# Optimization experiments

Measured on AMD Instinct MI355X. Metric: run time of the kernel, lower is better.

Reference implementation:

```python
"""One inference step (DEPTH layers) of a hybrid causal decoder trunk serving a prompt group and a sample group.

Layer (pre-RMSNorm, plain residual adds):
  xn = rmsnorm(h)
  one combined input projection xn @ w_in -> [GLU pair for mixer A (2*C_A) | u,v for mixer B (2*C_B) | branch gates (2*D_MODEL)]
  mixer A (Conformer conv module): GLU -> causal depthwise conv (width 31) -> LayerNorm over channels -> swish -> pointwise C_A->D_MODEL
  mixer B (chunked gMLP spatial gating): gelu -> u, v halves; u * (W_s[h] LN(v) + b[h]) over 128-position chunks, W_s lower-triangular per head group; -> pointwise C_B->D_MODEL
  merge: sigmoid(gate_A) * y_A + sigmoid(gate_B) * y_B, then one output projection D_MODEL->D_MODEL
  h = h + merge
  channel mixer (ConvFFN): up-projection to [a | b] (2*D_FF), causal depthwise conv (width 3) on a, gelu(conv(a)) * b, down-projection
  h = h + ffn
Final RMSNorm.

Inputs:
  x_prompt        (BATCH, SEQ, D_MODEL)            positions 0..SEQ-1
  x_sample        (DEC_BATCH, DEC_SEQ, D_MODEL)    positions PAST_LEN..PAST_LEN+DEC_SEQ-1
  state_conv_a    (DEPTH, DEC_BATCH, CONV_A_W-1, C_A)   last 30 GLU rows (mixer A conv input)
  state_ffn_conv  (DEPTH, DEC_BATCH, CONV_F_W-1, D_FF)  last 2 up-projected gate rows (ConvFFN conv input)
  weights with leading DEPTH axis (final norm gain: (D_MODEL,))
Outputs (tuple):
  y_prompt              (BATCH, SEQ, D_MODEL)
  y_sample              (DEC_BATCH, DEC_SEQ, D_MODEL)
  new_conv_a_prompt     (DEPTH, BATCH, CONV_A_W-1, C_A)
  new_conv_a_sample     (DEPTH, DEC_BATCH, CONV_A_W-1, C_A)
  new_chunk_v_sample    (DEPTH, DEC_BATCH, DEC_SEQ, C_B)   normalised v rows of the chunk opened at PAST_LEN
  new_ffn_conv_prompt   (DEPTH, BATCH, CONV_F_W-1, D_FF)
  new_ffn_conv_sample   (DEPTH, DEC_BATCH, CONV_F_W-1, D_FF)
"""
import jax, jax.numpy as jnp
from jax import lax

D_MODEL = 1024
BATCH = 8
SEQ = 2048
DEPTH = 1
DEC_BATCH = 128
DEC_SEQ = 4

C_A = D_MODEL
C_B = D_MODEL
CONV_A_W = 31
CHUNK = 128
H_B = 8
HD_B = C_B // H_B
D_FF = ((8 * D_MODEL // 3 + 127) // 128) * 128
CONV_F_W = 3
EPS = 1e-6
N_IN = 2 * C_A + 2 * C_B + 2 * D_MODEL


def _rmsnorm(x, g):
    xf = x.astype(jnp.float32)
    y = xf * lax.rsqrt(jnp.mean(xf * xf, axis=-1, keepdims=True) + EPS)
    return (y * g.astype(jnp.float32)).astype(x.dtype)


def _layernorm(x, g, b):
    xf = x.astype(jnp.float32)
    mu = jnp.mean(xf, axis=-1, keepdims=True)
    xc = xf - mu
    var = jnp.mean(xc * xc, axis=-1, keepdims=True)
    y = xc * lax.rsqrt(var + EPS) * g.astype(jnp.float32) + b.astype(jnp.float32)
    return y.astype(x.dtype)


def _causal_dwconv(x_full, w, b):
    c = x_full.shape[-1]
    out = lax.conv_general_dilated(
        x_full, w[:, None, :].astype(x_full.dtype), window_strides=(1,), padding='VALID',
        dimension_numbers=('NWC', 'WIO', 'NWC'), feature_group_count=c)
    return out + b.astype(out.dtype)


def _chunk_spatial_mix(v, w_s, b_s):
    n, t, c = v.shape
    L = min(t, CHUNK)
    t_pad = -(-t // L) * L
    if t_pad != t:
        v = jnp.pad(v, ((0, 0), (0, t_pad - t), (0, 0)))
    nc = t_pad // L
    vh = v.reshape(n, nc, L, H_B, HD_B)
    mask = jnp.tril(jnp.ones((L, L), dtype=bool))
    w = jnp.where(mask[None], w_s[:, :L, :L], 0.0).astype(v.dtype)
    bias = jnp.transpose(b_s[:, :L])[None, None, :, :, None].astype(v.dtype)
    s = jnp.einsum('hts,ncshd->ncthd', w, vh) + bias
    return s.reshape(n, t_pad, c)[:, :t]


def _token_mixers(xn, conv_prev, w_in, dw_a, b_dw_a, ln_a_g, ln_a_b, w_a_out,
                  ln_b_g, ln_b_b, w_s, b_s, w_b_out, w_out):
    proj = xn @ w_in.astype(xn.dtype)
    pa, pb, pg = jnp.split(proj, [2 * C_A, 2 * C_A + 2 * C_B], axis=-1)
    a_val, a_gate = jnp.split(pa, 2, axis=-1)
    glu = a_val * jax.nn.sigmoid(a_gate)
    glu_full = jnp.concatenate([conv_prev.astype(glu.dtype), glu], axis=1)
    conv_new = glu_full[:, -(CONV_A_W - 1):]
    ca = _causal_dwconv(glu_full, dw_a, b_dw_a)
    y_a = jax.nn.silu(_layernorm(ca, ln_a_g, ln_a_b)) @ w_a_out.astype(xn.dtype)
    z = jax.nn.gelu(pb, approximate=False)
    u, v = jnp.split(z, 2, axis=-1)
    v_n = _layernorm(v, ln_b_g, ln_b_b)
    y_b = (u * _chunk_spatial_mix(v_n, w_s, b_s)) @ w_b_out.astype(xn.dtype)
    g_a, g_b = jnp.split(jax.nn.sigmoid(pg), 2, axis=-1)
    out = (g_a * y_a + g_b * y_b) @ w_out.astype(xn.dtype)
    return out, conv_new, v_n


def _conv_ffn(xn, ffn_prev, w_up, dw_f, b_dw_f, w_down):
    h = xn @ w_up.astype(xn.dtype)
    a, b = jnp.split(h, 2, axis=-1)
    a_full = jnp.concatenate([ffn_prev.astype(a.dtype), a], axis=1)
    ffn_new = a_full[:, -(CONV_F_W - 1):]
    ac = _causal_dwconv(a_full, dw_f, b_dw_f)
    return (jax.nn.gelu(ac, approximate=False) * b) @ w_down.astype(xn.dtype), ffn_new


def setup_inputs(seed: int = 0) -> dict:
    key = jax.random.key(seed)
    ks = jax.random.split(key, 24)
    f32 = jnp.float32
    nrm = lambda k, shape, s: jax.random.normal(k, shape, f32) * s
    return {
        "x_prompt": nrm(ks[0], (BATCH, SEQ, D_MODEL), 1.0),
        "x_sample": nrm(ks[1], (DEC_BATCH, DEC_SEQ, D_MODEL), 1.0),
        "state_conv_a": nrm(ks[2], (DEPTH, DEC_BATCH, CONV_A_W - 1, C_A), 0.5),
        "state_ffn_conv": nrm(ks[3], (DEPTH, DEC_BATCH, CONV_F_W - 1, D_FF), 1.0),
        "g_mix": 1.0 + nrm(ks[4], (DEPTH, D_MODEL), 0.02),
        "w_in": nrm(ks[5], (DEPTH, D_MODEL, N_IN), D_MODEL ** -0.5),
        "dw_a": nrm(ks[6], (DEPTH, CONV_A_W, C_A), CONV_A_W ** -0.5),
        "b_dw_a": nrm(ks[7], (DEPTH, C_A), 0.01),
        "ln_a_g": 1.0 + nrm(ks[8], (DEPTH, C_A), 0.02),
        "ln_a_b": nrm(ks[9], (DEPTH, C_A), 0.01),
        "w_a_out": nrm(ks[10], (DEPTH, C_A, D_MODEL), C_A ** -0.5),
        "ln_b_g": 1.0 + nrm(ks[11], (DEPTH, C_B), 0.02),
        "ln_b_b": nrm(ks[12], (DEPTH, C_B), 0.01),
        "w_s": nrm(ks[13], (DEPTH, H_B, CHUNK, CHUNK), CHUNK ** -0.5),
        "b_s": 1.0 + nrm(ks[14], (DEPTH, H_B, CHUNK), 0.01),
        "w_b_out": nrm(ks[15], (DEPTH, C_B, D_MODEL), C_B ** -0.5),
        "w_out": nrm(ks[16], (DEPTH, D_MODEL, D_MODEL), D_MODEL ** -0.5),
        "g_ffn": 1.0 + nrm(ks[17], (DEPTH, D_MODEL), 0.02),
        "w_up": nrm(ks[18], (DEPTH, D_MODEL, 2 * D_FF), D_MODEL ** -0.5),
        "dw_f": nrm(ks[19], (DEPTH, CONV_F_W, D_FF), CONV_F_W ** -0.5),
        "b_dw_f": nrm(ks[20], (DEPTH, D_FF), 0.01),
        "w_down": nrm(ks[21], (DEPTH, D_FF, D_MODEL), D_FF ** -0.5),
        "g_final": 1.0 + nrm(ks[22], (D_MODEL,), 0.02),
    }


def reference(x_prompt, x_sample, state_conv_a, state_ffn_conv, g_mix, w_in, dw_a, b_dw_a,
              ln_a_g, ln_a_b, w_a_out, ln_b_g, ln_b_b, w_s, b_s, w_b_out, w_out,
              g_ffn, w_up, dw_f, b_dw_f, w_down, g_final):
    hp, hs = x_prompt, x_sample
    nb = x_prompt.shape[0]
    conv_p_list, conv_s_list, v_s_list, ffn_p_list, ffn_s_list = [], [], [], [], []
    for l in range(DEPTH):
        mix_w = (w_in[l], dw_a[l], b_dw_a[l], ln_a_g[l], ln_a_b[l], w_a_out[l],
                 ln_b_g[l], ln_b_b[l], w_s[l], b_s[l], w_b_out[l], w_out[l])
        ffn_w = (w_up[l], dw_f[l], b_dw_f[l], w_down[l])
        zero_conv = jnp.zeros((nb, CONV_A_W - 1, C_A), hp.dtype)
        zero_ffn = jnp.zeros((nb, CONV_F_W - 1, D_FF), hp.dtype)
        mp, conv_p, _ = _token_mixers(_rmsnorm(hp, g_mix[l]), zero_conv, *mix_w)
        hp = hp + mp
        fp, ffn_p = _conv_ffn(_rmsnorm(hp, g_ffn[l]), zero_ffn, *ffn_w)
        hp = hp + fp
        ms, conv_s, v_s = _token_mixers(_rmsnorm(hs, g_mix[l]), state_conv_a[l], *mix_w)
        hs = hs + ms
        fs, ffn_s = _conv_ffn(_rmsnorm(hs, g_ffn[l]), state_ffn_conv[l], *ffn_w)
        hs = hs + fs
        conv_p_list.append(conv_p)
        conv_s_list.append(conv_s)
        v_s_list.append(v_s)
        ffn_p_list.append(ffn_p)
        ffn_s_list.append(ffn_s)
    y_prompt = _rmsnorm(hp, g_final)
    y_sample = _rmsnorm(hs, g_final)
    new_conv_a_prompt = jnp.stack(conv_p_list, axis=0)
    new_conv_a_sample = jnp.stack(conv_s_list, axis=0)
    new_chunk_v_sample = jnp.stack(v_s_list, axis=0)
    new_ffn_conv_prompt = jnp.stack(ffn_p_list, axis=0)
    new_ffn_conv_sample = jnp.stack(ffn_s_list, axis=0)
    return (y_prompt, y_sample, new_conv_a_prompt, new_conv_a_sample, new_chunk_v_sample,
            new_ffn_conv_prompt, new_ffn_conv_sample)
```

## Files before the change

### kernel.hip

```cpp
#include <hip/hip_runtime.h>
#include <hip/hip_cooperative_groups.h>
#include <cstdio>
#include <cstdint>
namespace cg = cooperative_groups;
namespace pg8 {
#define PG8_LAS __attribute__((address_space(3)))
typedef unsigned short bf16_t;
typedef short bf16x8 __attribute__((ext_vector_type(8)));
typedef float f32x4 __attribute__((ext_vector_type(4)));
typedef unsigned u32x4 __attribute__((ext_vector_type(4)));
constexpr int BM = 256, BK = 64, HALF = 128, HTB = HALF * BK * 2  , STAGE_BYTES = 8 * HTB, NXCD = 8, WGM = 8;

__host__ __device__ __forceinline__ int lds_byte(int r, int c) { const int st = (r >> 4) * 2 + (c >> 5), rr = r & 15, cc = c & 31, ob = rr * 64 + cc * 2; return st * 1024 + (ob ^ (((ob >> 9) & 1) << 5)); }
__host__ __device__ __forceinline__ void stage_rc(int b, int& R, int& C) { const int st = b / 1024, sb = b % 1024, swz = sb ^ (((sb >> 9) & 1) << 5); R = (st >> 1) * 16 + swz / 64; C = (st & 1) * 32 + (swz % 64) / 2; }
__host__ __device__ __forceinline__ int perm32(int rho) { const int n = rho >> 4, i = rho & 15; return 8 * (i >> 2) + 4 * n + (i & 3); }

struct Unit { int pm, pn; };
struct Gemm { const bf16_t* A; const bf16_t* Bt; int M, N, K, lda; };

struct StaticOrder {
    int nM, nN, nwg, G, c;
    __host__ __device__ void init(int M, int N, int G_, int c_) { nM = M / BM; nN = N / BM; nwg = nM * nN; G = G_; c = c_; }
    __host__ __device__ bool next(int i, Unit& u) const {
        const long L = (long)i * G + c; if (L >= nwg) return false;
// ... 67 lines not shown
                for (int bj = 0; bj < 2; ++bj) { const int col = col0 + bj * HALF;
                    const u32x4 g = *(const u32x4*)(GG + row * 2048 + MODE * 1024 + col);
                    f32x4 v0 = acc[ai][bj][m][0], v1 = acc[ai][bj][m][1];
                    v0 = v0 * (f32x4){bf_lo(g.x), bf_hi(g.x), bf_lo(g.y), bf_hi(g.y)}; v1 = v1 * (f32x4){bf_lo(g.z), bf_hi(g.z), bf_lo(g.w), bf_hi(g.w)};
                    if (MODE == 1) { const u32x4 p = *(const u32x4*)(MG + row * 1024 + col);
                        v0 = v0 + (f32x4){bf_lo(p.x), bf_hi(p.x), bf_lo(p.y), bf_hi(p.y)}; v1 = v1 + (f32x4){bf_lo(p.z), bf_hi(p.z), bf_lo(p.w), bf_hi(p.w)}; }
                    u32x4 w; w.x = cvt_pk_bf16(v0[0], v0[1]); w.y = cvt_pk_bf16(v0[2], v0[3]); w.z = cvt_pk_bf16(v1[0], v1[1]); w.w = cvt_pk_bf16(v1[2], v1[3]);
                    *(u32x4*)(MG + row * 1024 + col) = w; }
                asm volatile("" ::: "memory"); }
    }
};
template <bool RB16> struct EpiRes {
    static constexpr bool PERM = false, AFTER_DRAIN = false;
    const float* R; const bf16_t* RB; float* Y; bf16_t* YB; float* ss;
    __device__ __forceinline__ void operator()(const f32x4 (&acc)[2][2][4][2], const Unit& u, int wr, int wc, int fr, int fq) const {
        const int row0 = u.pm * BM + wr * 64 + fr, col0 = u.pn * BM + wc * 32 + 4 * fq;
#pragma unroll
        for (int ai = 0; ai < 2; ++ai)
#pragma unroll
            for (int m = 0; m < 4; ++m) { const size_t row = (size_t)(row0 + ai * HALF + m * 16); float s = 0.f;
#pragma unroll
                for (int bj = 0; bj < 2; ++bj)
#pragma unroll
                    for (int n = 0; n < 2; ++n) { const size_t off = row * 1024 + col0 + bj * HALF + n * 16;
                        f32x4 h;
                        if (RB16) { const u32x2 p = *(const u32x2*)(RB + off); h = (f32x4){bf_lo(p.x), bf_hi(p.x), bf_lo(p.y), bf_hi(p.y)} + acc[ai][bj][m][n]; *(f32x4*)(Y + off) = h; }
                        else { h = *(const f32x4*)(R + off) + acc[ai][bj][m][n]; u32x2 w; w.x = cvt_pk_bf16(h[0], h[1]); w.y = cvt_pk_bf16(h[2], h[3]); *(u32x2*)(YB + off) = w; }
                        s += (h[0] * h[0] + h[1] * h[1]) + (h[2] * h[2] + h[3] * h[3]); }
                s += __shfl_xor(s, 16); s += __shfl_xor(s, 32);
                if (fq == 0) atomicAdd(ss + row, s);
                asm volatile("" ::: "memory"); }
    }
};
struct EpiUp {
    static constexpr bool PERM = true, AFTER_DRAIN = false;
    bf16_t* AB; const float* ss; int ldc;
    __device__ __forceinline__ void operator()(const f32x4 (&acc)[2][2][4][2], const Unit& u, int wr, int wc, int fr, int fq) const {
        const int row0 = u.pm * BM + wr * 64 + fr, col0 = u.pn * BM + wc * 32 + 8 * fq;
#pragma unroll
        for (int ai = 0; ai < 2; ++ai)
#pragma unroll
            for (int m = 0; m < 4; ++m) { const size_t row = (size_t)(row0 + ai * HALF + m * 16);
                const float rs = __builtin_amdgcn_rsqf(ss[row] * (1.0f / 1024.0f) + 1e-6f);
#pragma unroll
                for (int bj = 0; bj < 2; ++bj) { const f32x4 v0 = acc[ai][bj][m][0] * rs, v1 = acc[ai][bj][m][1] * rs;
                    u32x4 w; w.x = cvt_pk_bf16(v0[0], v0[1]); w.y = cvt_pk_bf16(v0[2], v0[3]); w.z = cvt_pk_bf16(v1[0], v1[1]); w.w = cvt_pk_bf16(v1[2], v1[3]);
                    *(u32x4*)(AB + row * ldc + col0 + bj * HALF) = w; } }
    }
};
template <class Epi, class Sched, bool ALIGN_EPI = false, bool SP2 = false>
__device__ __forceinline__ void gemm_phase(PG8_LAS unsigned char* lds, const Gemm g, const Sched& S, const Epi& E) {
    int tid_ = threadIdx.x; asm volatile("" : "+v"(tid_));
    const int tid = tid_, wid = __builtin_amdgcn_readfirstlane(tid >> 6), lane = tid & 63, wr = wid >> 2, wc = wid & 3, fr = lane & 15, fq = lane >> 4;
    const int K = g.K, nt = K / BK;
    unsigned voffA[2], voffB[2];
#pragma unroll
    for (int i = 0; i < 2; ++i) { int R, C; stage_rc(tid * 16 + i * 8192, R, C); const int Rb = Epi::PERM ? ((R & ~31) + perm32(R & 31)) : R;
        voffA[i] = (unsigned)(R * g.lda + C) * 2u; voffB[i] = (unsigned)(Rb * K + C) * 2u; }
    const size_t kstep = (size_t)(BK * 2);
    const size_t hA = (size_t)HALF * g.lda * 2, hB = (size_t)HALF * K * 2;
    const size_t tA = 2 * hA, tB = 2 * hB;
    const unsigned ldsw = (unsigned)wid * 1024u;
    const int aoff = lds_byte(wr * 64 + fr, fq * 8), boff = lds_byte(wc * 32 + fr, fq * 8);
#define PG8_SA(b, h) (((b) * 2 + (h)) * HTB)
#define PG8_SB(b, h) ((4 + (b) * 2 + (h)) * HTB)
#define PG8_STAGE(bufoff, gbase, voff) do { _Pragma("unroll") for (int _i = 0; _i < 2; ++_i) \
        __builtin_amdgcn_global_load_lds((const unsigned*)((const char*)(gbase) + (voff)[_i]), (PG8_LAS unsigned*)(lds + (bufoff) + ldsw + _i * 8192), 16, 0, 0); } while (0)
#define PG8_LDA(dst, b, h) do { _Pragma("unroll") for (int m = 0; m < 4; ++m) _Pragma("unroll") for (int k = 0; k < 2; ++k) dst[m][k] = *(const PG8_LAS bf16x8*)(lds + PG8_SA(b, h) + aoff + m * 2048 + k * 1024); } while (0)
#define PG8_LDB(dst, b, h) do { _Pragma("unroll") for (int n = 0; n < 2; ++n) _Pragma("unroll") for (int k = 0; k < 2; ++k) dst[n][k] = *(const PG8_LAS bf16x8*)(lds + PG8_SB(b, h) + boff + n * 2048 + k * 1024); } while (0)
#define PG8_MMA(ai, bj, At, Bt) do { __builtin_amdgcn_s_setprio(1); _Pragma("unroll") for (int m = 0; m < 4; ++m) _Pragma("unroll") for (int n = 0; n < 2; ++n) _Pragma("unroll") for (int k = 0; k < 2; ++k) \
        acc[ai][bj][m][n] = __builtin_amdgcn_mfma_f32_16x16x32_bf16(Bt[n][k], At[m][k], acc[ai][bj][m][n], 0, 0, 0); __builtin_amdgcn_s_setprio(0); } while (0)
#define PG8_WAIT_V(n) asm volatile("s_waitcnt vmcnt(" #n ")" ::: "memory")
#define PG8_WAIT_L(n) asm volatile("s_waitcnt lgkmcnt(" #n ")" ::: "memory")
#define PG8_BAR __builtin_amdgcn_s_barrier()
#define PG8_SCHED __builtin_amdgcn_sched_barrier(0)
    Unit cur, nxt; int ui = 0;
    if (!S.next(0, cur)) return;
    f32x4 acc[2][2][4][2];
#pragma unroll
    for (int a = 0; a < 2; ++a)
// ... 68 lines not shown
#pragma unroll
                    for (int n = 0; n < 2; ++n) acc[a][b][m][n] = (f32x4){0.f, 0.f, 0.f, 0.f};
        cur = nxt; cA = nA; cB = nB; ++ui;
        if constexpr (ALIGN_EPI) { if (wr == 1) PG8_BAR; }
    }
    PG8_WAIT_V(0);
    if constexpr (!ALIGN_EPI) { if (wr == 0) PG8_BAR; }
    PG8_BAR;
    if constexpr (Epi::AFTER_DRAIN) { E.fused(acc, cur, wr, wc, fr, fq, lds, wid, lane); S.done(cur); }
#undef PG8_SA
#undef PG8_SB
#undef PG8_STAGE
#undef PG8_LDA
#undef PG8_LDB
#undef PG8_MMA
#undef PG8_WAIT_V
#undef PG8_WAIT_L
#undef PG8_BAR
#undef PG8_SCHED
}
}

constexpr int DM = 1024, NBP = 8, SEQ = 2048, NBS = 128, TS = 4, MP = NBP * SEQ, MS = NBS * TS, MT = MP + MS;
constexpr int NIN = 6144, DFF = 2816, NUP = 2 * DFF, CAW = 31, HB = 8;
constexpr float EPS = 1e-6f;
constexpr int NWAVES = 8, NTHR = 512;
constexpr size_t O_Y = 0, O_CAP = (size_t)MT * DM, O_CAS = O_CAP + (size_t)NBP * 30 * DM, O_VS = O_CAS + (size_t)NBS * 30 * DM, O_FP = O_VS + (size_t)MS * DM, O_FS = O_FP + (size_t)NBP * 2 * DFF, O_END = O_FS + (size_t)NBS * 2 * DFF;
constexpr size_t MiB = 1u << 20;
constexpr size_t WS_SS1 = 0, WS_SS2 = 128 * 1024, WS_BAR = 512 * 1024;
constexpr size_t WS_WUP = 1 * MiB, WS_WDN = 12 * MiB, WS_WIN = 18 * MiB, WS_WA = 30 * MiB, WS_WB = 32 * MiB, WS_WO = 34 * MiB;
constexpr size_t WS_XN = 36 * MiB;
constexpr size_t WS_GLU = 69 * MiB, WS_UV = 102 * MiB, WS_GG = 168 * MiB;
constexpr size_t WS_MG = WS_GLU;
constexpr size_t WS_AB = WS_GLU;
constexpr size_t WS_END = WS_AB + (size_t)MT * NUP * 2;
static_assert(WS_END <= 256 * MiB && WS_GG + (size_t)MT * 2048 * 2 <= 256 * MiB, "d_ws map");
constexpr int LDS_BYTES = 147456;

#define LAS __attribute__((address_space(3)))
typedef unsigned short bf16;
typedef unsigned v4u __attribute__((ext_vector_type(4)));
typedef unsigned v2u __attribute__((ext_vector_type(2)));
typedef float f32x4 __attribute__((ext_vector_type(4)));
typedef float f32x2 __attribute__((ext_vector_type(2)));
typedef short bf16x8 __attribute__((ext_vector_type(8)));
#define LDS_WAIT() asm volatile("s_waitcnt lgkmcnt(0)" ::: "memory")
__device__ __forceinline__ unsigned f2bf(float f) { unsigned u = __builtin_bit_cast(unsigned, f); return (u + 0x7fffu + ((u >> 16) & 1u)) >> 16; }
__device__ __forceinline__ unsigned pk2(float lo, float hi) { return f2bf(lo) | (f2bf(hi) << 16); }
__device__ __forceinline__ float blo(unsigned u) { return __uint_as_float(u << 16); }
__device__ __forceinline__ float bhi(unsigned u) { return __uint_as_float(u & 0xffff0000u); }
__device__ __forceinline__ float sigmf(float x) { return __builtin_amdgcn_rcpf(1.0f + __builtin_amdgcn_exp2f(x * -1.44269504089f)); }
__device__ __forceinline__ float wave_sum(float v) {
#pragma unroll
    for (int o = 1; o < 64; o <<= 1) v += __shfl_xor(v, o);
    return v;
}

struct Args { const float* in[23]; float* out; unsigned char* ws; };
struct Frame { LAS unsigned char* lds; int tid, lane, wave, vcu, G; };
__device__ __forceinline__ Frame phase_frame(const Frame& F0) { Frame F = F0; int t = F0.tid; asm volatile("" : "+v"(t)); F.tid = t; F.lane = t & 63; return F; }

#define XB_TMO      128
#define XB_XCNT(j)  (256  + 64 * (j))
#define XB_XSUB(j)  (1280 + 64 * (j))
#define XB_XGEN(j)  (2304 + 64 * (j))
#define XB_TOP      3328
#define XB_TOPGEN   3392
#define XCD_BAR_WORDS 3456
#define XB_SPIN_CAP (1u << 18)
// ... 34 lines not shown
    if (threadIdx.x == 0) {
        unsigned* bar = b.bar;
        __builtin_amdgcn_s_waitcnt(0);
        unsigned nloc = b.st[0], nx = b.st[1];
        if (nloc == 0u) { xcd_barrier_complete(bar, b.x, nloc, nx); b.st[0] = nloc; b.st[1] = nx; }
        const unsigned old = xb_add(&bar[XB_XSUB(b.x)], 1u);
        const unsigned gen = old / nloc;
        if (old + 1u == (gen + 1u) * nloc) {
            __builtin_amdgcn_fence(__ATOMIC_RELEASE, "agent");
            asm volatile("s_waitcnt vmcnt(0)" ::: "memory");
            const unsigned og = xb_add(&bar[XB_TOP], 1u);
            const unsigned tg = og / nx;
            if (og + 1u == (tg + 1u) * nx) xb_add(&bar[XB_TOPGEN], 1u);
            else XB_SPIN(xb_ld(&bar[XB_TOPGEN]) == tg, bar);
            __builtin_amdgcn_fence(__ATOMIC_ACQUIRE, "agent");
            xb_add(&bar[XB_XGEN(b.x)], 1u);
            asm volatile("s_waitcnt vmcnt(0)" ::: "memory");
        } else {
            XB_SPIN(xb_ld(&bar[XB_XGEN(b.x)]) == gen, bar);
            __builtin_amdgcn_fence(__ATOMIC_ACQUIRE, "agent");
            asm volatile("s_waitcnt vmcnt(0)" ::: "memory");
        }
    }
    __syncthreads();
}

__device__ __forceinline__ void p0_transpose_item(const float* W, int K, int N, bf16* WT, int mode, const float* kscale, LAS float* scr, int item, int lane) {
    const int nblk = N / 32, kb = item / nblk, nb = item % nblk, k0 = 64 * kb, n0 = 32 * nb;
#pragma unroll 8
    for (int i = 0; i < 32; ++i) { const int kk = 2 * i + (lane >> 5); float v = W[(size_t)(k0 + kk) * N + n0 + (lane & 31)]; if (kscale) v *= kscale[k0 + kk]; scr[kk * 33 + (lane & 31)] = v; }
    LDS_WAIT(); asm volatile("" ::: "memory");
    int n0m = n0;
    if (mode == 1 && n0 < 2048) { const int half = n0 >= 1024 ? 1 : 0, ch = n0 - 1024 * half; n0m = 256 * (ch >> 7) + 128 * half + (ch & 127); }
    const int c = lane & 7;
#pragma unroll
    for (int j = 0; j < 4; ++j) { const int n = (lane >> 3) + 8 * j; const LAS float* s = scr + (8 * c) * 33 + n;
        v4u o; o.x = pk2(s[0 * 33], s[1 * 33]); o.y = pk2(s[2 * 33], s[3 * 33]); o.z = pk2(s[4 * 33], s[5 * 33]); o.w = pk2(s[6 * 33], s[7 * 33]);
        *(v4u*)(WT + (size_t)(n0m + n) * K + k0 + 8 * c) = o; }
    LDS_WAIT(); asm volatile("" ::: "memory");
}
__device__ __forceinline__ void rms_row_to_bf16(const float* xrow, const float* g, bf16* orow, int lane) {
    const f32x4* xr = (const f32x4*)xrow + lane; const f32x4* gr = (const f32x4*)g + lane;
    f32x4 v[4]; float s = 0.f;
#pragma unroll
    for (int j = 0; j < 4; ++j) { v[j] = xr[64 * j]; s += (v[j].x * v[j].x + v[j].y * v[j].y) + (v[j].z * v[j].z + v[j].w * v[j].w); }
    const float rstd = 1.0f / sqrtf(wave_sum(s) * (1.f / DM) + EPS);
    unsigned long long* o8 = (unsigned long long*)orow + lane;
#pragma unroll
    for (int j = 0; j < 4; ++j) { const f32x4 gg = gr[64 * j]; o8[64 * j] = (unsigned long long)pk2(v[j].x * rstd * gg.x, v[j].y * rstd * gg.y) | ((unsigned long long)pk2(v[j].z * rstd * gg.z, v[j].w * rstd * gg.w) << 32); }
}
__device__ __forceinline__ void p0_prologue(const Frame& F0, const Args& a) {
    const Frame F = phase_frame(F0);
    unsigned char* ws = a.ws;
    LAS float* scr = (LAS float*)(F.lds + F.wave * 16384);
    const int gw = F.vcu * NWAVES + F.wave, NGW = F.G * NWAVES;
    constexpr int I_IN = (DM / 64) * (NIN / 32), I_SQ = (DM / 64) * (DM / 32), I_UP = (DM / 64) * (NUP / 32), I_DN = (DFF / 64) * (DM / 32);
    constexpr int NITEMS = I_IN + 3 * I_SQ + I_UP + I_DN;
    for (int it = gw; it < NITEMS; it += NGW) {
        int r = it;
        if (r < I_IN) { p0_transpose_item(a.in[5], DM, NIN, (bf16*)(ws + WS_WIN), 1, nullptr, scr, r, F.lane); continue; } r -= I_IN;
        if (r < I_SQ) { p0_transpose_item(a.in[10], DM, DM, (bf16*)(ws + WS_WA), 0, nullptr, scr, r, F.lane); continue; } r -= I_SQ;
        if (r < I_SQ) { p0_transpose_item(a.in[15], DM, DM, (bf16*)(ws + WS_WB), 0, nullptr, scr, r, F.lane); continue; } r -= I_SQ;
        if (r < I_SQ) { p0_transpose_item(a.in[16], DM, DM, (bf16*)(ws + WS_WO), 0, nullptr, scr, r, F.lane); continue; } r -= I_SQ;
        if (r < I_UP) { p0_transpose_item(a.in[18], DM, NUP, (bf16*)(ws + WS_WUP), 0, a.in[17], scr, r, F.lane); continue; } r -= I_UP;
        p0_transpose_item(a.in[21], DFF, DM, (bf16*)(ws + WS_WDN), 0, nullptr, scr, r, F.lane);
    }
    bf16* XN = (bf16*)(ws + WS_XN);
    for (int m = gw; m < MT; m += NGW) {
        const float* xr = m < MP ? a.in[0] + (size_t)m * DM : a.in[1] + (size_t)(m - MP) * DM;
        rms_row_to_bf16(xr, a.in[4], XN + (size_t)m * DM, F.lane);
    }
    float* ss = (float*)(ws + WS_SS1);
    for (int i = F.vcu * NTHR + F.tid; i < (int)(2 * WS_SS2 / 4); i += F.G * NTHR) ss[i] = 0.f;

}

__device__ __forceinline__ void ln_silu_row(const LAS float* src, bf16* dst, const float* g, const float* bt, int lane) {
    f32x4 v[4]; float s = 0.f;
#pragma unroll
    for (int j = 0; j < 4; ++j) { v[j] = *(const LAS f32x4*)(src + 4 * lane + 256 * j); s += (v[j].x + v[j].y) + (v[j].z + v[j].w); }
    const float mean = wave_sum(s) * (1.f / DM); float s2 = 0.f;
#pragma unroll
    for (int j = 0; j < 4; ++j) { v[j] = v[j] - mean; s2 += (v[j].x * v[j].x + v[j].y * v[j].y) + (v[j].z * v[j].z + v[j].w * v[j].w); }
    const float rstd = 1.0f / sqrtf(wave_sum(s2) * (1.f / DM) + EPS);
#pragma unroll
    for (int j = 0; j < 4; ++j) { const f32x4 gg = *(const f32x4*)(g + 4 * lane + 256 * j), bb = *(const f32x4*)(bt + 4 * lane + 256 * j);
        f32x4 y = v[j] * rstd * gg + bb; y = (f32x4){y.x * sigmf(y.x), y.y * sigmf(y.y), y.z * sigmf(y.z), y.w * sigmf(y.w)};
        v2u w; w.x = pk2(y.x, y.y); w.y = pk2(y.z, y.w); *(v2u*)(dst + 4 * lane + 256 * j) = w; }
}
__device__ __forceinline__ void convA_prompt(const Frame& F0, const Args& a, const unsigned* G32, bf16* ACTA, size_t grow0, bool has_hist, float* capout) {
    const Frame F = phase_frame(F0);
    const int c0 = 2 * F.tid;
    LAS float* CB = (LAS float*)F.lds;
    const float* dw = a.in[6];
    f32x2 w[CAW];
#pragma unroll
    for (int k = 0; k < CAW; ++k) w[k] = *(const f32x2*)(dw + k * DM + c0);
// ... 126 lines not shown
            *(v2u*)up = o;
        }
        __syncthreads();
    }
}
__device__ __forceinline__ void mixB_sample(const Frame& F0, const Args& a, bf16* UV, int s, float* out_vs) {
    const Frame F = phase_frame(F0);
    LAS float* SV = (LAS float*)F.lds;
    const float* lng = a.in[11]; const float* lnb = a.in[12]; const float* w_s = a.in[13]; const float* b_s = a.in[14];
    const size_t R0 = (size_t)MP + 4 * s;
    if (F.wave < 4) {
        const int t = F.wave; float x[16], mean, rstd; ln_stats16(UV + (R0 + t) * 2048 + 1024, F.lane, x, mean, rstd);
#pragma unroll
        for (int hf = 0; hf < 2; ++hf) { const int c = 512 * hf + 8 * F.lane;
#pragma unroll
            for (int q = 0; q < 2; ++q) { const f32x4 g = *(const f32x4*)(lng + c + 4 * q), b = *(const f32x4*)(lnb + c + 4 * q);
                const f32x4 xv = (f32x4){x[8 * hf + 4 * q], x[8 * hf + 4 * q + 1], x[8 * hf + 4 * q + 2], x[8 * hf + 4 * q + 3]};
                const f32x4 y = (xv - mean) * rstd * g + b;
                *(f32x4*)(out_vs + ((size_t)4 * s + t) * DM + c + 4 * q) = y; *(LAS f32x4*)(SV + t * DM + c + 4 * q) = y; } }
    }
    __syncthreads();
    const int c0 = 2 * F.tid, h = c0 >> 7;
#pragma unroll
    for (int t = 0; t < 4; ++t) {
        const float bsv = b_s[h * 128 + t]; float s0 = bsv, s1 = bsv;
#pragma unroll
        for (int sp = 0; sp <= t; ++sp) { const float wv = w_s[((size_t)h * 128 + t) * 128 + sp]; const f32x2 vv = *(const LAS f32x2*)(SV + sp * DM + c0); s0 += wv * vv.x; s1 += wv * vv.y; }
        unsigned* up = (unsigned*)(UV + (R0 + t) * 2048 + c0); const unsigned uu = *up;
        *up = pk2(blo(uu) * s0, bhi(uu) * s1);
    }
    __syncthreads();
}

__device__ __forceinline__ void unpack8(const v4u p, float (&x)[8]) { x[0] = blo(p.x); x[1] = bhi(p.x); x[2] = blo(p.y); x[3] = bhi(p.y); x[4] = blo(p.z); x[5] = bhi(p.z); x[6] = blo(p.w); x[7] = bhi(p.w); }
__device__ __forceinline__ void ld8f(const float* p, float (&x)[8]) { const f32x4 a = *(const f32x4*)p, b = *(const f32x4*)(p + 4); x[0] = a.x; x[1] = a.y; x[2] = a.z; x[3] = a.w; x[4] = b.x; x[5] = b.y; x[6] = b.z; x[7] = b.w; }
__device__ __forceinline__ void st8f(float* p, const float (&x)[8]) { *(f32x4*)p = (f32x4){x[0], x[1], x[2], x[3]}; *(f32x4*)(p + 4) = (f32x4){x[4], x[5], x[6], x[7]}; }
__device__ __forceinline__ void p6_ffn_act(const Frame& F0, const Args& a, float* out) {
    const Frame F = phase_frame(F0);
    bf16* AB = (bf16*)(a.ws + WS_AB);
    constexpr int NG = DFF / 8, RUN = 16, NPI = (MP / RUN) * NG, NSI = NBS * NG;
    const float* dwf = a.in[19]; const float* bdw = a.in[20]; const float* stf = a.in[3];
    for (int it = F.vcu * NTHR + F.tid; it < NPI + NSI; it += F.G * NTHR) {
        float a2[8], a1[8]; size_t row0; int nrows, c; float* fo = nullptr; int fofrom = 0;
        if (it < NPI) { const int run = it / NG, cgp = it - run * NG; c = cgp * 8; row0 = (size_t)run * RUN; nrows = RUN; const int t0 = (int)(row0 & (SEQ - 1));
            if (t0 > 0) { unpack8(*(const v4u*)(AB + (row0 - 2) * NUP + c), a2); unpack8(*(const v4u*)(AB + (row0 - 1) * NUP + c), a1); }
            else {
#pragma unroll
                for (int j = 0; j < 8; ++j) { a2[j] = 0.f; a1[j] = 0.f; } }
            if (t0 == SEQ - RUN) { fo = out + O_FP + (size_t)(row0 >> 11) * 2 * DFF + c; fofrom = RUN - 2; }
        } else { const int i2 = it - NPI, s = i2 / NG, cgp = i2 - s * NG; c = cgp * 8; row0 = (size_t)MP + 4 * s; nrows = 4;
            ld8f(stf + ((size_t)s * 2 + 0) * DFF + c, a2); ld8f(stf + ((size_t)s * 2 + 1) * DFF + c, a1);
            fo = out + O_FS + (size_t)s * 2 * DFF + c; fofrom = 2; }
        float w0[8], w1[8], w2[8], bs[8]; ld8f(dwf + c, w0); ld8f(dwf + DFF + c, w1); ld8f(dwf + 2 * DFF + c, w2); ld8f(bdw + c, bs);
        for (int i = 0; i < nrows; ++i) {
            bf16* ap = AB + (row0 + i) * NUP + c; float a0[8], bb[8]; unpack8(*(const v4u*)ap, a0); unpack8(*(const v4u*)(ap + DFF), bb);
            float o[8];
#pragma unroll
            for (int j = 0; j < 8; j += 2) { f32x2 cv = (f32x2){a2[j] * w0[j] + a1[j] * w1[j] + a0[j] * w2[j] + bs[j], a2[j + 1] * w0[j + 1] + a1[j + 1] * w1[j + 1] + a0[j + 1] * w2[j + 1] + bs[j + 1]};
                cv = pg8::gelu_pk(cv); o[j] = cv.x * bb[j]; o[j + 1] = cv.y * bb[j + 1]; }
            v4u w; w.x = pk2(o[0], o[1]); w.y = pk2(o[2], o[3]); w.z = pk2(o[4], o[5]); w.w = pk2(o[6], o[7]);
            *(v4u*)(ap + DFF) = w;
            if (fo && i >= fofrom) st8f(fo + (size_t)(i - fofrom) * DFF, a0);
#pragma unroll
            for (int j = 0; j < 8; ++j) { a2[j] = a1[j]; a1[j] = a0[j]; }
        }
    }
}


struct SmallSrc { const bf16* A; int lda; const bf16* Bt; };
template <int NSRC, class Epi>
__device__ __forceinline__ void small_gemm(const Frame& F0, const SmallSrc (&src)[NSRC], int K, int N, const Epi& E) {
    const Frame F = phase_frame(F0);
    const int fr = F.lane & 15, fq = F.lane >> 4;
    const int ntn = N / 16, ntiles = (MS / 16) * ntn;
    for (int tile = F.vcu * NWAVES + F.wave; tile < ntiles; tile += F.G * NWAVES) {
        const int tm = tile / ntn, tn = tile - tm * ntn;
        f32x4 acc[NSRC];
#pragma unroll
        for (int sidx = 0; sidx < NSRC; ++sidx) {
            const bf16* ap = src[sidx].A + (size_t)(16 * tm + fr) * src[sidx].lda + 8 * fq;
            const bf16* bp = src[sidx].Bt + (size_t)(16 * tn + fr) * K + 8 * fq;
            f32x4 c = (f32x4){0.f, 0.f, 0.f, 0.f};
#pragma unroll 1
            for (int k = 0; k < K; k += 256) {
                bf16x8 af[8], bfm[8];
#pragma unroll
                for (int i = 0; i < 8; ++i) { af[i] = *(const bf16x8*)(ap + k + 32 * i); bfm[i] = *(const bf16x8*)(bp + k + 32 * i); }
#pragma unroll
                for (int i = 0; i < 8; ++i) c = __builtin_amdgcn_mfma_f32_16x16x32_bf16(bfm[i], af[i], c, 0, 0, 0);
            }
            acc[sidx] = c;
        }
        E(acc, 16 * tm + fr, 16 * tn + 4 * fq, fq);
    }
}
struct SEpiMerge {
    bf16* MG; const bf16* GG;
    __device__ __forceinline__ void operator()(const f32x4 (&acc)[2], int r, int c, int fq) const {
        const size_t row = (size_t)MP + r;
        const v2u ga = *(const v2u*)(GG + row * 2048 + c), gb = *(const v2u*)(GG + row * 2048 + 1024 + c);
        v2u o; o.x = pk2(blo(ga.x) * acc[0][0] + blo(gb.x) * acc[1][0], bhi(ga.x) * acc[0][1] + bhi(gb.x) * acc[1][1]);
        o.y = pk2(blo(ga.y) * acc[0][2] + blo(gb.y) * acc[1][2], bhi(ga.y) * acc[0][3] + bhi(gb.y) * acc[1][3]);
        *(v2u*)(MG + row * DM + c) = o;
    }
};
template <bool RB16> struct SEpiRes {
    const float* R; const bf16* RB; float* Y; bf16* YB; float* ss;
    __device__ __forceinline__ void operator()(const f32x4 (&acc)[1], int r, int c, int fq) const {
        const size_t off = (size_t)r * DM + c;
        f32x4 h;
        if (RB16) { const v2u p = *(const v2u*)(RB + off); h = (f32x4){blo(p.x), bhi(p.x), blo(p.y), bhi(p.y)} + acc[0]; *(f32x4*)(Y + off) = h; }
        else { h = *(const f32x4*)(R + off) + acc[0]; v2u w; w.x = pk2(h[0], h[1]); w.y = pk2(h[2], h[3]); *(v2u*)(YB + off) = w; }
        float sq = (h[0] * h[0] + h[1] * h[1]) + (h[2] * h[2] + h[3] * h[3]);
        sq += __shfl_xor(sq, 16); sq += __shfl_xor(sq, 32);
        if (fq == 0) atomicAdd(ss + r, sq);
    }
};

__global__ void __launch_bounds__(NTHR, 2) fwd_mega(Args a) {
    extern __shared__ __attribute__((aligned(16))) unsigned char lds_raw[];
    cg::grid_group grid = cg::this_grid();
    Frame F; F.lds = (LAS unsigned char*)lds_raw; F.tid = threadIdx.x; F.lane = F.tid & 63; F.wave = __builtin_amdgcn_readfirstlane(F.tid >> 6);
    F.G = gridDim.x; { const int bx = blockIdx.x; F.vcu = (F.G % 8 == 0) ? (bx % 8) * (F.G / 8) + bx / 8 : bx; }
    unsigned char* ws = a.ws; float* out = a.out;
    volatile LAS unsigned* bst = (volatile LAS unsigned*)(F.lds + 131072 + 64);
    if (F.tid < 2) bst[F.tid] = 0u;
    __syncthreads();
    bf16* XN = (bf16*)(ws + WS_XN); bf16* GLU = (bf16*)(ws + WS_GLU); bf16* UV = (bf16*)(ws + WS_UV); bf16* GG = (bf16*)(ws + WS_GG);
    bf16* MG = (bf16*)(ws + WS_MG); bf16* AB = (bf16*)(ws + WS_AB); bf16* ACTA = (bf16*)(out + O_Y);
    float* ss1 = (float*)(ws + WS_SS1); float* ss2 = (float*)(ws + WS_SS2);

    const XcdBarrier bar = xcd_barrier_post((unsigned*)(ws + WS_BAR), bst);
    if (a.ws == nullptr) grid.sync();
    p0_prologue(F, a);
    xcd_barrier(bar);
    { pg8::Gemm g{XN, (const bf16*)(ws + WS_WIN), MT, NIN, DM, DM}; pg8::StaticOrder S; S.init(MT, NIN, F.G, (int)blockIdx.x);
      pg8::EpiG1 E{GLU, UV, GG};
      pg8::gemm_phase<pg8::EpiG1, pg8::StaticOrder, true, true>(F.lds, g, S, E); }
    xcd_barrier(bar);
    for (int u = F.vcu; u < 256; u += F.G) {
        mixB_prompt(F, a, UV, u >> 1, u & 1);
        { const int b = u >> 5, t0 = (u & 31) * 64; const bool last = (u & 31) == 31;
          convA_prompt(F, a, (const unsigned*)GLU, ACTA, (size_t)b * SEQ + t0, t0 > 0, last ? out + O_CAP + (size_t)b * 30 * DM : nullptr); }
        if (u < 128) convA_sample(F, a, (const unsigned*)GLU, ACTA, u, a.in[2] + (size_t)u * 30 * DM, out + O_CAS + (size_t)u * 30 * DM);
        else mixB_sample(F, a, UV, u - 128, out + O_VS);
    }
    xcd_barrier(bar);
    { const SmallSrc src[2] = {{ACTA + (size_t)MP * DM, DM, (const bf16*)(ws + WS_WA)}, {UV + (size_t)MP * 2048, 2048, (const bf16*)(ws + WS_WB)}};
      SEpiMerge E{MG, GG}; small_gemm<2, SEpiMerge>(F, src, DM, DM, E); }
    { pg8::Gemm g{ACTA, (const bf16*)(ws + WS_WA), MP, DM, DM, DM}; pg8::StaticOrder S; S.init(MP, DM, F.G, (int)blockIdx.x);
      pg8::EpiMerge<0> E{MG, GG};
      pg8::gemm_phase<pg8::EpiMerge<0>, pg8::StaticOrder, true, true>(F.lds, g, S, E); }
    { pg8::Gemm g{UV, (const bf16*)(ws + WS_WB), MP, DM, DM, 2048}; pg8::StaticOrder S; S.init(MP, DM, F.G, (int)blockIdx.x);
      pg8::EpiMerge<1> E{MG, GG};
      pg8::gemm_phase<pg8::EpiMerge<1>, pg8::StaticOrder, true, true>(F.lds, g, S, E); }
    xcd_barrier(bar);
    { const SmallSrc src[1] = {{MG + (size_t)MP * DM, DM, (const bf16*)(ws + WS_WO)}};
      SEpiRes<false> E{a.in[1], nullptr, nullptr, XN + (size_t)MP * DM, ss1 + MP}; small_gemm<1, SEpiRes<false>>(F, src, DM, DM, E); }
    { pg8::Gemm g{MG, (const bf16*)(ws + WS_WO), MP, DM, DM, DM}; pg8::StaticOrder S; S.init(MP, DM, F.G, (int)blockIdx.x);
      pg8::EpiRes<false> E{a.in[0], nullptr, nullptr, XN, ss1};
      pg8::gemm_phase<pg8::EpiRes<false>, pg8::StaticOrder, true, true>(F.lds, g, S, E); }
    xcd_barrier(bar);
    { pg8::Gemm g{XN, (const bf16*)(ws + WS_WUP), MT, NUP, DM, DM}; pg8::StaticOrder S; S.init(MT, NUP, F.G, (int)blockIdx.x);
      pg8::EpiUp E{AB, ss1, NUP};
      pg8::gemm_phase<pg8::EpiUp, pg8::StaticOrder, true, true>(F.lds, g, S, E); }
    xcd_barrier(bar);
    p6_ffn_act(F, a, out);
    xcd_barrier(bar);
    { const SmallSrc src[1] = {{AB + (size_t)MP * NUP + DFF, NUP, (const bf16*)(ws + WS_WDN)}};
      SEpiRes<true> E{nullptr, XN + (size_t)MP * DM, out + O_Y + (size_t)MP * DM, nullptr, ss2 + MP}; small_gemm<1, SEpiRes<true>>(F, src, DFF, DM, E); }
    { pg8::Gemm g{AB + DFF, (const bf16*)(ws + WS_WDN), MP, DM, DFF, NUP}; pg8::StaticOrder S; S.init(MP, DM, F.G, (int)blockIdx.x);
      pg8::EpiRes<true> E{nullptr, XN, out + O_Y, nullptr, ss2};
      pg8::gemm_phase<pg8::EpiRes<true>, pg8::StaticOrder, true, true>(F.lds, g, S, E); }
    xcd_barrier(bar);
    { const Frame F8 = phase_frame(F); const float* gf = a.in[22];
      for (int m = F8.vcu * NWAVES + F8.wave; m < MT; m += F.G * NWAVES) {
          f32x4* yr = (f32x4*)(out + O_Y + (size_t)m * DM) + F8.lane; const f32x4* gr = (const f32x4*)gf + F8.lane;
          const float rstd = 1.0f / sqrtf(ss2[m] * (1.f / DM) + EPS);
#pragma unroll
          for (int j = 0; j < 4; ++j) yr[64 * j] = yr[64 * j] * rstd * gr[64 * j]; } }
}

extern "C" void kernel_launch(void* const* d_in, const int* in_sizes, int n_in, void* d_out, int out_size, void* d_ws, size_t ws_size, hipStream_t stream) {
    static int grid = 0;
    if (grid == 0) {
        if (n_in != 23 || (size_t)out_size != O_END || ws_size < WS_END) { fprintf(stderr, "kernel_launch: unexpected shapes: n_in %d out %d ws %zu\n", n_in, out_size, ws_size); grid = -1; return; }
        int dev = 0, cus = 0, per_cu = 0;
        if (hipGetDevice(&dev) != hipSuccess || hipDeviceGetAttribute(&cus, hipDeviceAttributeMultiprocessorCount, dev) != hipSuccess) { grid = -1; return; }
        if (hipFuncSetAttribute((const void*)fwd_mega, hipFuncAttributeMaxDynamicSharedMemorySize, LDS_BYTES) != hipSuccess) { fprintf(stderr, "kernel_launch: hipFuncSetAttribute failed\n"); grid = -1; return; }
        if (hipOccupancyMaxActiveBlocksPerMultiprocessor(&per_cu, (const void*)fwd_mega, NTHR, LDS_BYTES) != hipSuccess || per_cu < 1) { fprintf(stderr, "kernel_launch: occupancy query says %d\n", per_cu); per_cu = 1; }
        (void)hipGetLastError();
        grid = cus * 1;
        fprintf(stderr, "kernel_launch: cus %d per_cu %d grid %d\n", cus, per_cu, grid);
    }
    if (grid < 0) return;
    if (hipMemsetAsync((char*)d_ws + WS_BAR, 0, XCD_BAR_WORDS * 4, stream) != hipSuccess) { fprintf(stderr, "kernel_launch: memset failed\n"); return; }
    Args a{};
    for (int i = 0; i < 23; ++i) a.in[i] = (const float*)d_in[i];
    a.out = (float*)d_out; a.ws = (unsigned char*)d_ws;
    void* args[] = {&a};
    hipError_t e = hipLaunchCooperativeKernel((const void*)fwd_mega, dim3(grid), dim3(NTHR), args, LDS_BYTES, stream);
    if (e != hipSuccess) fprintf(stderr, "kernel_launch: cooperative launch failed: %s (grid %d)\n", hipGetErrorString(e), grid);
}
```

Baseline: 987.8 us.

## Fuse ConvFFN depthwise conv and GELU gating into up-projection GEMM epilogue

The up-projection weights are now column-interleaved so each GEMM tile holds matching a and b channels. The epilogue computes the width-3 causal conv with lane shuffles, applies GELU gating and writes only the D_FF-wide activation instead of the full 2*D_FF a|b buffer. Rows at 64-row block boundaries cannot see their predecessors in-register, so edge rows are saved to side buffers and recomputed in a small fixup pass. This removes a full read-modify-write pass over the up-projection output, at the cost of heavier epilogue register pressure and an extra fixup phase.

After: 970.5 us. Within noise of the previous version (-1.8%).

```diff
diff --git a/kernel.hip b/kernel.hip
--- a/kernel.hip
+++ b/kernel.hip
@@ -123,20 +123,54 @@
                 asm volatile("" ::: "memory"); }
     }
 };
-struct EpiUp {
+struct EpiUpFused {
     static constexpr bool PERM = true, AFTER_DRAIN = false;
-    bf16_t* AB; const float* ss; int ldc;
+    bf16_t* ACT; const float* ss; const float* dwf; const float* bdw; const float* stf; float* sideLast; float* sideFirst; float* out_fs;
     __device__ __forceinline__ void operator()(const f32x4 (&acc)[2][2][4][2], const Unit& u, int wr, int wc, int fr, int fq) const {
-        const int row0 = u.pm * BM + wr * 64 + fr, col0 = u.pn * BM + wc * 32 + 8 * fq;
-#pragma unroll
-        for (int ai = 0; ai < 2; ++ai)
-#pragma unroll
-            for (int m = 0; m < 4; ++m) { const size_t row = (size_t)(row0 + ai * HALF + m * 16);
+        constexpr int DFF_ = 2816, MP_ = 16384;
+        const int cch = u.pn * 128 + wc * 32 + 8 * fq;
+        const int lane = fq * 16 + fr, src1 = (lane & 48) | ((fr - 1) & 15), src2 = (lane & 48) | ((fr - 2) & 15);
+        f32x4 w0[2], w1[2], w2[2], bs[2];
+#pragma unroll
+        for (int n = 0; n < 2; ++n) { w0[n] = *(const f32x4*)(dwf + cch + 4 * n); w1[n] = *(const f32x4*)(dwf + DFF_ + cch + 4 * n); w2[n] = *(const f32x4*)(dwf + 2 * DFF_ + cch + 4 * n); bs[n] = *(const f32x4*)(bdw + cch + 4 * n); }
+        const bool sample = u.pm >= 64;
+#pragma unroll
+        for (int ai = 0; ai < 2; ++ai) {
+            const int blk = u.pm * 4 + ai * 2 + wr;
+            f32x4 p1[2], p2[2];
+#pragma unroll
+            for (int n = 0; n < 2; ++n) { p1[n] = (f32x4){0.f, 0.f, 0.f, 0.f}; p2[n] = (f32x4){0.f, 0.f, 0.f, 0.f}; }
+#pragma unroll
+            for (int m = 0; m < 4; ++m) {
+                const int row = blk * 64 + 16 * m + fr;
                 const float rs = __builtin_amdgcn_rsqf(ss[row] * (1.0f / 1024.0f) + 1e-6f);
-#pragma unroll
-                for (int bj = 0; bj < 2; ++bj) { const f32x4 v0 = acc[ai][bj][m][0] * rs, v1 = acc[ai][bj][m][1] * rs;
-                    u32x4 w; w.x = cvt_pk_bf16(v0[0], v0[1]); w.y = cvt_pk_bf16(v0[2], v0[3]); w.z = cvt_pk_bf16(v1[0], v1[1]); w.w = cvt_pk_bf16(v1[2], v1[3]);
-                    *(u32x4*)(AB + row * ldc + col0 + bj * HALF) = w; } }
+                const int t4 = fr & 3, sq = (row - MP_) >> 2;
+                u32x4 wout;
+#pragma unroll
+                for (int n = 0; n < 2; ++n) {
+                    const f32x4 av = acc[ai][0][m][n] * rs, bv = acc[ai][1][m][n] * rs;
+                    f32x4 r1, r2;
+#pragma unroll
+                    for (int j = 0; j < 4; ++j) { r1[j] = __shfl(av[j], src1); r2[j] = __shfl(av[j], src2); }
+                    f32x4 x1, x2;
+                    if (!sample) {
+                        x1 = fr == 0 ? p1[n] : r1; x2 = fr < 2 ? p2[n] : r2;
+                        if (m == 0 && fr < 2) { float* sf = sideFirst + ((size_t)(blk * 2 + fr) * 2) * DFF_ + cch + 4 * n; *(f32x4*)sf = av; *(f32x4*)(sf + DFF_) = bv; }
+                        if (m == 3 && fr >= 14) *(f32x4*)(sideLast + (size_t)(blk * 2 + fr - 14) * DFF_ + cch + 4 * n) = av;
+                    } else {
+                        const f32x4 s0 = *(const f32x4*)(stf + ((size_t)sq * 2 + 0) * DFF_ + cch + 4 * n), s1 = *(const f32x4*)(stf + ((size_t)sq * 2 + 1) * DFF_ + cch + 4 * n);
+                        x1 = t4 >= 1 ? r1 : s1; x2 = t4 >= 2 ? r2 : (t4 == 1 ? s1 : s0);
+                        if (t4 >= 2) *(f32x4*)(out_fs + ((size_t)sq * 2 + (t4 - 2)) * DFF_ + cch + 4 * n) = av;
+                    }
+                    p1[n] = r1; p2[n] = r2;
+                    const f32x4 cv = w0[n] * x2 + w1[n] * x1 + w2[n] * av + bs[n];
+                    const f32x2 g0 = gelu_pk((f32x2){cv[0], cv[1]}), g1 = gelu_pk((f32x2){cv[2], cv[3]});
+                    const unsigned lo = cvt_pk_bf16(g0.x * bv[0], g0.y * bv[1]), hi = cvt_pk_bf16(g1.x * bv[2], g1.y * bv[3]);
+                    if (n == 0) { wout.x = lo; wout.y = hi; } else { wout.z = lo; wout.w = hi; }
+                }
+                *(u32x4*)(ACT + (size_t)row * DFF_ + cch) = wout;
+            }
+        }
     }
 };
 template <class Epi, class Sched, bool ALIGN_EPI = false, bool SP2 = false>
@@ -271,9 +305,10 @@
 constexpr size_t WS_XN = 36 * MiB;
 constexpr size_t WS_GLU = 69 * MiB, WS_UV = 102 * MiB, WS_GG = 168 * MiB;
 constexpr size_t WS_MG = WS_GLU;
-constexpr size_t WS_AB = WS_GLU;
-constexpr size_t WS_END = WS_AB + (size_t)MT * NUP * 2;
-static_assert(WS_END <= 256 * MiB && WS_GG + (size_t)MT * 2048 * 2 <= 256 * MiB, "d_ws map");
+constexpr size_t WS_ACT = WS_GLU;
+constexpr size_t WS_SL = 192 * MiB, WS_SF = 200 * MiB;
+constexpr size_t WS_END = WS_SF + (size_t)256 * 4 * DFF * 4;
+static_assert(WS_ACT + (size_t)MT * DFF * 2 <= WS_SL && WS_SL + (size_t)256 * 2 * DFF * 4 <= WS_SF && WS_END <= 256 * MiB && WS_GG + (size_t)MT * 2048 * 2 <= 256 * MiB, "d_ws map");
 constexpr int LDS_BYTES = 147456;
 
 #define LAS __attribute__((address_space(3)))
@@ -374,6 +409,7 @@
     LDS_WAIT(); asm volatile("" ::: "memory");
     int n0m = n0;
     if (mode == 1 && n0 < 2048) { const int half = n0 >= 1024 ? 1 : 0, ch = n0 - 1024 * half; n0m = 256 * (ch >> 7) + 128 * half + (ch & 127); }
+    if (mode == 2) { const int half = n0 >= 2816 ? 1 : 0, ch = n0 - 2816 * half; n0m = 256 * (ch >> 7) + 128 * half + (ch & 127); }
     const int c = lane & 7;
 #pragma unroll
     for (int j = 0; j < 4; ++j) { const int n = (lane >> 3) + 8 * j; const LAS float* s = scr + (8 * c) * 33 + n;
@@ -404,7 +440,7 @@
         if (r < I_SQ) { p0_transpose_item(a.in[10], DM, DM, (bf16*)(ws + WS_WA), 0, nullptr, scr, r, F.lane); continue; } r -= I_SQ;
         if (r < I_SQ) { p0_transpose_item(a.in[15], DM, DM, (bf16*)(ws + WS_WB), 0, nullptr, scr, r, F.lane); continue; } r -= I_SQ;
         if (r < I_SQ) { p0_transpose_item(a.in[16], DM, DM, (bf16*)(ws + WS_WO), 0, nullptr, scr, r, F.lane); continue; } r -= I_SQ;
-        if (r < I_UP) { p0_transpose_item(a.in[18], DM, NUP, (bf16*)(ws + WS_WUP), 0, a.in[17], scr, r, F.lane); continue; } r -= I_UP;
+        if (r < I_UP) { p0_transpose_item(a.in[18], DM, NUP, (bf16*)(ws + WS_WUP), 2, a.in[17], scr, r, F.lane); continue; } r -= I_UP;
         p0_transpose_item(a.in[21], DFF, DM, (bf16*)(ws + WS_WDN), 0, nullptr, scr, r, F.lane);
     }
     bf16* XN = (bf16*)(ws + WS_XN);
@@ -597,41 +633,33 @@
     __syncthreads();
 }
 
-__device__ __forceinline__ void unpack8(const v4u p, float (&x)[8]) { x[0] = blo(p.x); x[1] = bhi(p.x); x[2] = blo(p.y); x[3] = bhi(p.y); x[4] = blo(p.z); x[5] = bhi(p.z); x[6] = blo(p.w); x[7] = bhi(p.w); }
 __device__ __forceinline__ void ld8f(const float* p, float (&x)[8]) { const f32x4 a = *(const f32x4*)p, b = *(const f32x4*)(p + 4); x[0] = a.x; x[1] = a.y; x[2] = a.z; x[3] = a.w; x[4] = b.x; x[5] = b.y; x[6] = b.z; x[7] = b.w; }
 __device__ __forceinline__ void st8f(float* p, const float (&x)[8]) { *(f32x4*)p = (f32x4){x[0], x[1], x[2], x[3]}; *(f32x4*)(p + 4) = (f32x4){x[4], x[5], x[6], x[7]}; }
-__device__ __forceinline__ void p6_ffn_act(const Frame& F0, const Args& a, float* out) {
+__device__ __forceinline__ void p6_fixup(const Frame& F0, const Args& a, float* out) {
     const Frame F = phase_frame(F0);
-    bf16* AB = (bf16*)(a.ws + WS_AB);
-    constexpr int NG = DFF / 8, RUN = 16, NPI = (MP / RUN) * NG, NSI = NBS * NG;
-    const float* dwf = a.in[19]; const float* bdw = a.in[20]; const float* stf = a.in[3];
-    for (int it = F.vcu * NTHR + F.tid; it < NPI + NSI; it += F.G * NTHR) {
-        float a2[8], a1[8]; size_t row0; int nrows, c; float* fo = nullptr; int fofrom = 0;
-        if (it < NPI) { const int run = it / NG, cgp = it - run * NG; c = cgp * 8; row0 = (size_t)run * RUN; nrows = RUN; const int t0 = (int)(row0 & (SEQ - 1));
-            if (t0 > 0) { unpack8(*(const v4u*)(AB + (row0 - 2) * NUP + c), a2); unpack8(*(const v4u*)(AB + (row0 - 1) * NUP + c), a1); }
-            else {
-#pragma unroll
-                for (int j = 0; j < 8; ++j) { a2[j] = 0.f; a1[j] = 0.f; } }
-            if (t0 == SEQ - RUN) { fo = out + O_FP + (size_t)(row0 >> 11) * 2 * DFF + c; fofrom = RUN - 2; }
-        } else { const int i2 = it - NPI, s = i2 / NG, cgp = i2 - s * NG; c = cgp * 8; row0 = (size_t)MP + 4 * s; nrows = 4;
-            ld8f(stf + ((size_t)s * 2 + 0) * DFF + c, a2); ld8f(stf + ((size_t)s * 2 + 1) * DFF + c, a1);
-            fo = out + O_FS + (size_t)s * 2 * DFF + c; fofrom = 2; }
-        float w0[8], w1[8], w2[8], bs[8]; ld8f(dwf + c, w0); ld8f(dwf + DFF + c, w1); ld8f(dwf + 2 * DFF + c, w2); ld8f(bdw + c, bs);
-        for (int i = 0; i < nrows; ++i) {
-            bf16* ap = AB + (row0 + i) * NUP + c; float a0[8], bb[8]; unpack8(*(const v4u*)ap, a0); unpack8(*(const v4u*)(ap + DFF), bb);
+    bf16* ACT = (bf16*)(a.ws + WS_ACT); const float* SL = (const float*)(a.ws + WS_SL); const float* SF = (const float*)(a.ws + WS_SF);
+    constexpr int NG = DFF / 8, NIT = 256 * 2 * NG;
+    const float* dwf = a.in[19]; const float* bdw = a.in[20];
+    for (int it = F.vcu * NTHR + F.tid; it < NIT; it += F.G * NTHR) {
+        const int bi = it / NG, cgp = it - bi * NG, c = cgp * 8, blk = bi >> 1, i = bi & 1;
+        if ((blk & 31) != 0) {
+            float l0[8], l1[8], f0[8], f1[8], fb[8], w0[8], w1[8], w2[8], bs[8];
+            ld8f(SL + ((size_t)(blk - 1) * 2 + 0) * DFF + c, l0); ld8f(SL + ((size_t)(blk - 1) * 2 + 1) * DFF + c, l1);
+            ld8f(SF + ((size_t)(blk * 2 + 0) * 2 + 0) * DFF + c, f0); ld8f(SF + ((size_t)(blk * 2 + 1) * 2 + 0) * DFF + c, f1); ld8f(SF + ((size_t)(blk * 2 + i) * 2 + 1) * DFF + c, fb);
+            ld8f(dwf + c, w0); ld8f(dwf + DFF + c, w1); ld8f(dwf + 2 * DFF + c, w2); ld8f(bdw + c, bs);
             float o[8];
 #pragma unroll
-            for (int j = 0; j < 8; j += 2) { f32x2 cv = (f32x2){a2[j] * w0[j] + a1[j] * w1[j] + a0[j] * w2[j] + bs[j], a2[j + 1] * w0[j + 1] + a1[j + 1] * w1[j + 1] + a0[j + 1] * w2[j + 1] + bs[j + 1]};
-                cv = pg8::gelu_pk(cv); o[j] = cv.x * bb[j]; o[j + 1] = cv.y * bb[j + 1]; }
+            for (int j = 0; j < 8; j += 2) {
+                const float x2a = i == 0 ? l0[j] : l1[j], x1a = i == 0 ? l1[j] : f0[j], x0a = i == 0 ? f0[j] : f1[j];
+                const float x2b = i == 0 ? l0[j + 1] : l1[j + 1], x1b = i == 0 ? l1[j + 1] : f0[j + 1], x0b = i == 0 ? f0[j + 1] : f1[j + 1];
+                f32x2 cv = (f32x2){x2a * w0[j] + x1a * w1[j] + x0a * w2[j] + bs[j], x2b * w0[j + 1] + x1b * w1[j + 1] + x0b * w2[j + 1] + bs[j + 1]};
+                cv = pg8::gelu_pk(cv); o[j] = cv.x * fb[j]; o[j + 1] = cv.y * fb[j + 1]; }
             v4u w; w.x = pk2(o[0], o[1]); w.y = pk2(o[2], o[3]); w.z = pk2(o[4], o[5]); w.w = pk2(o[6], o[7]);
-            *(v4u*)(ap + DFF) = w;
-            if (fo && i >= fofrom) st8f(fo + (size_t)(i - fofrom) * DFF, a0);
-#pragma unroll
-            for (int j = 0; j < 8; ++j) { a2[j] = a1[j]; a1[j] = a0[j]; }
-        }
-    }
-}
-
+            *(v4u*)(ACT + ((size_t)blk * 64 + i) * DFF + c) = w;
+        }
+        if ((blk & 31) == 31) { float l[8]; ld8f(SL + ((size_t)blk * 2 + i) * DFF + c, l); st8f(out + O_FP + ((size_t)(blk >> 5) * 2 + i) * DFF + c, l); }
+    }
+}
 
 struct SmallSrc { const bf16* A; int lda; const bf16* Bt; };
 template <int NSRC, class Epi>
@@ -693,7 +721,7 @@
     if (F.tid < 2) bst[F.tid] = 0u;
     __syncthreads();
     bf16* XN = (bf16*)(ws + WS_XN); bf16* GLU = (bf16*)(ws + WS_GLU); bf16* UV = (bf16*)(ws + WS_UV); bf16* GG = (bf16*)(ws + WS_GG);
-    bf16* MG = (bf16*)(ws + WS_MG); bf16* AB = (bf16*)(ws + WS_AB); bf16* ACTA = (bf16*)(out + O_Y);
+    bf16* MG = (bf16*)(ws + WS_MG); bf16* ACT = (bf16*)(ws + WS_ACT); bf16* ACTA = (bf16*)(out + O_Y);
     float* ss1 = (float*)(ws + WS_SS1); float* ss2 = (float*)(ws + WS_SS2);
 
     const XcdBarrier bar = xcd_barrier_post((unsigned*)(ws + WS_BAR), bst);
@@ -728,14 +756,14 @@
       pg8::gemm_phase<pg8::EpiRes<false>, pg8::StaticOrder, true, true>(F.lds, g, S, E); }
     xcd_barrier(bar);
     { pg8::Gemm g{XN, (const bf16*)(ws + WS_WUP), MT, NUP, DM, DM}; pg8::StaticOrder S; S.init(MT, NUP, F.G, (int)blockIdx.x);
-      pg8::EpiUp E{AB, ss1, NUP};
-      pg8::gemm_phase<pg8::EpiUp, pg8::StaticOrder, true, true>(F.lds, g, S, E); }
+      pg8::EpiUpFused E{ACT, ss1, a.in[19], a.in[20], a.in[3], (float*)(ws + WS_SL), (float*)(ws + WS_SF), out + O_FS};
+      pg8::gemm_phase<pg8::EpiUpFused, pg8::StaticOrder, true, true>(F.lds, g, S, E); }
     xcd_barrier(bar);
-    p6_ffn_act(F, a, out);
+    p6_fixup(F, a, out);
     xcd_barrier(bar);
-    { const SmallSrc src[1] = {{AB + (size_t)MP * NUP + DFF, NUP, (const bf16*)(ws + WS_WDN)}};
+    { const SmallSrc src[1] = {{ACT + (size_t)MP * DFF, DFF, (const bf16*)(ws + WS_WDN)}};
       SEpiRes<true> E{nullptr, XN + (size_t)MP * DM, out + O_Y + (size_t)MP * DM, nullptr, ss2 + MP}; small_gemm<1, SEpiRes<true>>(F, src, DFF, DM, E); }
-    { pg8::Gemm g{AB + DFF, (const bf16*)(ws + WS_WDN), MP, DM, DFF, NUP}; pg8::StaticOrder S; S.init(MP, DM, F.G, (int)blockIdx.x);
+    { pg8::Gemm g{ACT, (const bf16*)(ws + WS_WDN), MP, DM, DFF, DFF}; pg8::StaticOrder S; S.init(MP, DM, F.G, (int)blockIdx.x);
       pg8::EpiRes<true> E{nullptr, XN, out + O_Y, nullptr, ss2};
       pg8::gemm_phase<pg8::EpiRes<true>, pg8::StaticOrder, true, true>(F.lds, g, S, E); }
     xcd_barrier(bar);
```
